# Kernel tuning notes

Measured on AMD Instinct MI355X. Metric: run time of the kernel, lower is better.

The kernel has to match this reference:

```python
"""Hybrid parallel-branch decoder trunk: DEPTH post-norm (DeepNorm) layers.

Each layer reads the residual stream x (B, S, D) and applies ONE combined input
projection whose columns are partitioned among four parallel branches plus the
merge gates:
  A: causal multi-scale pooling mixer (windows 2/4/8/16, cumulative-sum form)
  B: gated linear attention (GLA, low-rank data-dependent decay, chunked)
  C: sliding-window (128) grouped-query attention with per-head sinks and
     partial rotary (first quarter of each head, theta 500000), banded blocks
  D: cross-attention (4 heads) into 256 memory tokens mem (B, 256, D)
Each branch output is multiplied by its own SiLU gate path, projected to D,
scaled by a per-channel sigmoid merge gate, summed, passed through one output
projection, and x <- LayerNorm(alpha * x + out).
Inputs: x (B,S,D) f32, mem (B,256,D) f32, positions (B,S) int32, weights.
Output: (B, S, D).
"""
import jax, jax.numpy as jnp
from jax import lax
import numpy as np

D_MODEL = 4096
BATCH = 2
SEQ = 4096
DEPTH = 2

MEM_LEN = 256
N_BRANCH = 4
BRANCH_WIDTH = D_MODEL // 4
POOL_WINDOWS = (2, 4, 8, 16)
POOL_GROUP = BRANCH_WIDTH // 4
GLA_HEADS = 4
GLA_DK = BRANCH_WIDTH // 2
GLA_DV = BRANCH_WIDTH
GLA_HEAD_DK = GLA_DK // GLA_HEADS
GLA_HEAD_DV = GLA_DV // GLA_HEADS
GLA_RANK = 16
GLA_TAU = 16.0
GLA_CHUNK = 64
SWA_HEAD_DIM = 64
SWA_Q_HEADS = BRANCH_WIDTH // SWA_HEAD_DIM
SWA_KV_HEADS = SWA_Q_HEADS // 8
SWA_GROUP = SWA_Q_HEADS // SWA_KV_HEADS
SWA_KV_WIDTH = SWA_KV_HEADS * SWA_HEAD_DIM
WINDOW = 128
SWA_BLOCK = 128
ROPE_THETA = 500000.0
ROPE_DIM = SWA_HEAD_DIM // 4
XA_HEADS = 4
XA_HEAD_DIM = BRANCH_WIDTH // XA_HEADS
LN_EPS = 1e-5
DEEPNORM_ALPHA = (2 * DEPTH) ** 0.25
DEEPNORM_BETA = (8 * DEPTH) ** -0.25

IN_SPLITS = (
    BRANCH_WIDTH, BRANCH_WIDTH,
    GLA_DK, GLA_DK, GLA_DV, GLA_DV, GLA_RANK,
    BRANCH_WIDTH, SWA_KV_WIDTH, SWA_KV_WIDTH, BRANCH_WIDTH,
    BRANCH_WIDTH, BRANCH_WIDTH,
    N_BRANCH * D_MODEL,
)
D_IN = sum(IN_SPLITS)


def _split_points():
    return [int(v) for v in np.cumsum(IN_SPLITS)[:-1]]


def layer_norm(x, g, b):
    xf = x.astype(jnp.float32)
    mu = jnp.mean(xf, axis=-1, keepdims=True)
    var = jnp.mean(jnp.square(xf - mu), axis=-1, keepdims=True)
    y = (xf - mu) * lax.rsqrt(var + LN_EPS) * g.astype(jnp.float32) + b.astype(jnp.float32)
    return y.astype(x.dtype)


def rope_partial(x, positions):
    half = ROPE_DIM // 2
    inv_freq = ROPE_THETA ** (-jnp.arange(0, ROPE_DIM, 2, dtype=jnp.float32) / ROPE_DIM)
    ang = positions.astype(jnp.float32)[:, :, None] * inv_freq
    cos = jnp.cos(ang)[:, :, None, :]
    sin = jnp.sin(ang)[:, :, None, :]
    xf = x.astype(jnp.float32)
    x1, x2, rest = xf[..., :half], xf[..., half:ROPE_DIM], xf[..., ROPE_DIM:]
    out = jnp.concatenate([x1 * cos - x2 * sin, x2 * cos + x1 * sin, rest], axis=-1)
    return out.astype(x.dtype)


def pool_mixer(u, w_pool, pool_scale):
    S = u.shape[1]
    t = jnp.arange(S)
    outs = []
    for gi, w in enumerate(POOL_WINDOWS):
        ug = u[..., gi * POOL_GROUP:(gi + 1) * POOL_GROUP].astype(jnp.float32)
        c = jnp.cumsum(ug, axis=1)
        c_lag = jnp.pad(c, ((0, 0), (w, 0), (0, 0)))[:, :S]
        cnt = jnp.minimum(t + 1, w).astype(jnp.float32)[None, :, None]
        pooled = (c - c_lag) / cnt - ug
        outs.append(jnp.einsum('bsc,cd->bsd', pooled.astype(u.dtype), w_pool[gi]))
    return jnp.concatenate(outs, axis=-1) * pool_scale


def gla_mixer(q, k, v, lr, w_gla_up, b_gla, gla_norm):
    B, S, _ = q.shape
    C = GLA_CHUNK
    n = S // C
    log_a = jax.nn.log_sigmoid((lr @ w_gla_up + b_gla).astype(jnp.float32)) / GLA_TAU

    def to_chunks(a, hd):
        return a.astype(jnp.float32).reshape(B, n, C, GLA_HEADS, hd).transpose(1, 0, 3, 2, 4)

    qc = to_chunks(q, GLA_HEAD_DK) * (GLA_HEAD_DK ** -0.5)
    kc = to_chunks(k, GLA_HEAD_DK)
    vc = to_chunks(v, GLA_HEAD_DV)
    gc = to_chunks(log_a, GLA_HEAD_DK)
    tri = jnp.tril(jnp.ones((C, C), dtype=bool))

    def step(state, inp):
        qb, kb, vb, gb = inp
        b = jnp.cumsum(gb, axis=2)
        o_inter = jnp.einsum('bhcd,bhde->bhce', qb * jnp.exp(b), state)
        diff = b[:, :, :, None, :] - b[:, :, None, :, :]
        diff = jnp.where(tri[None, None, :, :, None], diff, -jnp.inf)
        attn = jnp.sum(qb[:, :, :, None, :] * kb[:, :, None, :, :] * jnp.exp(diff), axis=-1)
        o_intra = jnp.einsum('bhij,bhje->bhie', attn, vb)
        b_last = b[:, :, -1:, :]
        k_dec = kb * jnp.exp(b_last - b)
        state = jnp.exp(b_last[:, :, 0, :])[..., None] * state + jnp.einsum('bhcd,bhce->bhde', k_dec, vb)
        return state, o_inter + o_intra

    state0 = jnp.zeros((B, GLA_HEADS, GLA_HEAD_DK, GLA_HEAD_DV), jnp.float32)
    _, o = lax.scan(step, state0, (qc, kc, vc, gc))
    o = o.transpose(1, 0, 3, 2, 4).reshape(B, S, GLA_HEADS, GLA_HEAD_DV)
    o = o * lax.rsqrt(jnp.mean(jnp.square(o), axis=-1, keepdims=True) + LN_EPS)
    o = o.reshape(B, S, GLA_DV) * gla_norm.astype(jnp.float32)
    return o.astype(q.dtype)


def swa_mixer(q, k, v, positions, sinks):
    B, S, _ = q.shape
    nb = S // SWA_BLOCK
    q = rope_partial(q.reshape(B, S, SWA_Q_HEADS, SWA_HEAD_DIM), positions) * (SWA_HEAD_DIM ** -0.5)
    k = rope_partial(k.reshape(B, S, SWA_KV_HEADS, SWA_HEAD_DIM), positions)
    v = v.reshape(B, S, SWA_KV_HEADS, SWA_HEAD_DIM)
    qb = q.reshape(B, nb, SWA_BLOCK, SWA_KV_HEADS, SWA_GROUP, SWA_HEAD_DIM)

    def band(a):
        ap = jnp.pad(a, ((0, 0), (SWA_BLOCK, 0), (0, 0), (0, 0)))
        ap = ap.reshape(B, nb + 1, SWA_BLOCK, SWA_KV_HEADS, SWA_HEAD_DIM)
        return jnp.concatenate([ap[:, :-1], ap[:, 1:]], axis=2)

    kb, vb = band(k), band(v)
    s = jnp.einsum('bnqkgd,bnskd->bnkgqs', qb, kb).astype(jnp.float32)
    qi = jnp.arange(SWA_BLOCK)
    sj = jnp.arange(2 * SWA_BLOCK)
    blk = jnp.arange(nb)
    diff = qi[:, None] + SWA_BLOCK - sj[None, :]
    key_abs = blk[:, None] * SWA_BLOCK - SWA_BLOCK + sj[None, :]
    valid = ((diff >= 0) & (diff < WINDOW))[None, :, :] & (key_abs >= 0)[:, None, :]
    s = jnp.where(valid[None, :, None, None, :, :], s, -jnp.inf)
    sink = sinks.astype(jnp.float32).reshape(SWA_KV_HEADS, SWA_GROUP)[None, None, :, :, None, None]
    sink = jnp.broadcast_to(sink, s.shape[:-1] + (1,))
    p = jax.nn.softmax(jnp.concatenate([s, sink], axis=-1), axis=-1)[..., :-1]
    o = jnp.einsum('bnkgqs,bnskd->bnqkgd', p.astype(vb.dtype), vb)
    return o.reshape(B, S, BRANCH_WIDTH)


def mem_attn(q, mem, w_mem_kv):
    B, S, _ = q.shape
    M = mem.shape[1]
    mkv = mem @ w_mem_kv
    mk = mkv[..., :BRANCH_WIDTH].reshape(B, M, XA_HEADS, XA_HEAD_DIM)
    mv = mkv[..., BRANCH_WIDTH:].reshape(B, M, XA_HEADS, XA_HEAD_DIM)
    qh = q.reshape(B, S, XA_HEADS, XA_HEAD_DIM)
    s = jnp.einsum('bshd,bmhd->bhsm', qh, mk).astype(jnp.float32) * (XA_HEAD_DIM ** -0.5)
    p = jax.nn.softmax(s, axis=-1)
    o = jnp.einsum('bhsm,bmhd->bshd', p.astype(mv.dtype), mv)
    return o.reshape(B, S, BRANCH_WIDTH)


def hybrid_layer(x, mem, positions, w_in, w_pool, pool_scale, w_gla_up, b_gla, gla_norm,
                 sinks, w_mem_kv, w_branch, w_out, ln_g, ln_b):
    h = x @ w_in
    (pool_u, pool_g, gq, gk, gv, gg, glr, sq, sk, sv, sg, xq, xg, mg) = jnp.split(h, _split_points(), axis=-1)
    o_pool = pool_mixer(pool_u, w_pool, pool_scale) * jax.nn.silu(pool_g)
    o_gla = gla_mixer(gq, gk, gv, glr, w_gla_up, b_gla, gla_norm) * jax.nn.silu(gg)
    o_swa = swa_mixer(sq, sk, sv, positions, sinks) * jax.nn.silu(sg)
    o_mem = mem_attn(xq, mem, w_mem_kv) * jax.nn.silu(xg)
    branches = (o_pool, o_gla, o_swa, o_mem)
    y = None
    for bi in range(N_BRANCH):
        gate = jax.nn.sigmoid(mg[..., bi * D_MODEL:(bi + 1) * D_MODEL])
        term = gate * (branches[bi] @ w_branch[bi])
        y = term if y is None else y + term
    out = y @ w_out
    return layer_norm(DEEPNORM_ALPHA * x + out, ln_g, ln_b)


def setup_inputs(seed: int = 0) -> dict:
    key = jax.random.key(seed)
    ks = jax.random.split(key, 16)
    f32 = jnp.float32
    x = jax.random.normal(ks[0], (BATCH, SEQ, D_MODEL), f32)
    mem = jax.random.normal(ks[1], (BATCH, MEM_LEN, D_MODEL), f32)
    offset = jax.random.randint(ks[2], (BATCH, 1), 0, 1024, dtype=jnp.int32)
    positions = (offset + jnp.arange(SEQ, dtype=jnp.int32)[None, :]).astype(jnp.int32)
    w_in = jax.random.normal(ks[3], (DEPTH, D_MODEL, D_IN), f32) * D_MODEL ** -0.5
    w_pool = jax.random.normal(ks[4], (DEPTH, len(POOL_WINDOWS), POOL_GROUP, POOL_GROUP), f32) * POOL_GROUP ** -0.5
    pool_scale = 1.0 + 0.02 * jax.random.normal(ks[5], (DEPTH, BRANCH_WIDTH), f32)
    w_gla_up = jax.random.normal(ks[6], (DEPTH, GLA_RANK, GLA_DK), f32) * GLA_RANK ** -0.5
    b_gla = 0.01 * jax.random.normal(ks[7], (DEPTH, GLA_DK), f32)
    gla_norm = 1.0 + 0.02 * jax.random.normal(ks[8], (DEPTH, GLA_DV), f32)
    sinks = 0.5 * jax.random.normal(ks[9], (DEPTH, SWA_Q_HEADS), f32)
    w_mem_kv = jax.random.normal(ks[10], (DEPTH, D_MODEL, 2 * BRANCH_WIDTH), f32) * D_MODEL ** -0.5
    w_branch = jax.random.normal(ks[11], (DEPTH, N_BRANCH, BRANCH_WIDTH, D_MODEL), f32) * (BRANCH_WIDTH ** -0.5 * DEEPNORM_BETA)
    w_out = jax.random.normal(ks[12], (DEPTH, D_MODEL, D_MODEL), f32) * (D_MODEL ** -0.5 * DEEPNORM_BETA)
    ln_g = 1.0 + 0.02 * jax.random.normal(ks[13], (DEPTH, D_MODEL), f32)
    ln_b = 0.02 * jax.random.normal(ks[14], (DEPTH, D_MODEL), f32)
    return {"x": x, "mem": mem, "positions": positions, "w_in": w_in, "w_pool": w_pool,
            "pool_scale": pool_scale, "w_gla_up": w_gla_up, "b_gla": b_gla, "gla_norm": gla_norm,
            "sinks": sinks, "w_mem_kv": w_mem_kv, "w_branch": w_branch, "w_out": w_out,
            "ln_g": ln_g, "ln_b": ln_b}


def reference(x, mem, positions, w_in, w_pool, pool_scale, w_gla_up, b_gla, gla_norm,
              sinks, w_mem_kv, w_branch, w_out, ln_g, ln_b):
    for l in range(DEPTH):
        x = hybrid_layer(x, mem, positions, w_in[l], w_pool[l], pool_scale[l], w_gla_up[l],
                         b_gla[l], gla_norm[l], sinks[l], w_mem_kv[l], w_branch[l], w_out[l],
                         ln_g[l], ln_b[l])
    return x
```

## Files before the change

### kernel.hip

```cpp
#include <hip/hip_runtime.h>
#include <cstdio>
#include <cstdint>

#ifndef F8ASM1
#define F8ASM1 0
#endif
#ifndef F8NB
#define F8NB 1
#endif
#ifndef MK_PER_PHASE
#define MK_PER_PHASE 0
#endif

#define DI __device__ __forceinline__
#define LAS __attribute__((address_space(3)))
#define GAS __attribute__((address_space(1)))
typedef unsigned short bf16;
typedef short bf16x8 __attribute__((ext_vector_type(8)));
typedef short s16x4 __attribute__((ext_vector_type(4)));
typedef short v4i16_t __attribute__((ext_vector_type(4)));
typedef float f32x4 __attribute__((ext_vector_type(4)));
typedef float f32x2 __attribute__((ext_vector_type(2)));
typedef unsigned u32x4 __attribute__((ext_vector_type(4)));
typedef unsigned u32x2 __attribute__((ext_vector_type(2)));
// ... 398 lines not shown
        return w == 0 ? MEMB + (size_t)u.pm * TSTEP : WKV + (size_t)lx * 2048 * 4096 * 2 + (size_t)(1024 + u.pm * 256) * 4096 * 2;
    }
    DI const char* bbase(const pg8::Unit& u) const {
        if (u.gi == 0) return WT + (size_t)u.pn * TSTEP;
        const int lx = (u.gi - 1) >> 1, w = (u.gi - 1) & 1;
        return w == 0 ? WKV + (size_t)lx * 2048 * 4096 * 2 + (size_t)u.pn * TSTEP : MEMB + (size_t)u.pn * TSTEP;
    }
};

DI int win_src_col(int n) { return n < 5120 ? n : (n < C_LR ? n + 16 : (n < C_LR + 16 ? n - C_LR + 5120 : -1)); }
template <bool WIN> DI void transpose_item(const float* W, size_t ldw, bf16* WT, size_t ldt, int k0, int n0, int kd0, LAS float* scr, int lane) {
    const int nn = lane & 31; int sc = n0 + nn; if (WIN) sc = win_src_col(sc);
    const float* src = W + (size_t)(k0 + (lane >> 5)) * ldw + (sc < 0 ? 0 : sc);
    float v[32];
#pragma unroll
    for (int i = 0; i < 32; ++i) v[i] = src[(size_t)(2 * i) * ldw];
#pragma unroll
    for (int i = 0; i < 32; ++i) scr[(2 * i + (lane >> 5)) * 33 + nn] = (sc < 0) ? 0.f : v[i];
    LDS_WAIT();
    const int c = lane & 7;
#pragma unroll
    for (int j = 0; j < 4; ++j) { const int n = (lane >> 3) + 8 * j; const LAS float* s = scr + (8 * c) * 33 + n;
        u32x4 o; o.x = pk2(s[0 * 33], s[1 * 33]); o.y = pk2(s[2 * 33], s[3 * 33]); o.z = pk2(s[4 * 33], s[5 * 33]); o.w = pk2(s[6 * 33], s[7 * 33]);
        *(u32x4*)(WT + (size_t)(n0 + n) * ldt + kd0 + 8 * c) = o; }
    LDS_WAIT();
}
DI void transpose_item_f8(const float* W, size_t ldw, unsigned char* WT, size_t ldt, int k0, int n0, LAS float* scr, int lane) {
    const int nn = lane & 31; const int sc = win_src_col(n0 + nn);
    const float* src = W + (size_t)(k0 + (lane >> 5)) * ldw + sc;
#pragma unroll
    for (int h = 0; h < 2; ++h) {
        float v[32];
#pragma unroll
        for (int i = 0; i < 32; ++i) v[i] = src[(size_t)(64 * h + 2 * i) * ldw];
#pragma unroll
        for (int i = 0; i < 32; ++i) scr[(64 * h + 2 * i + (lane >> 5)) * 33 + nn] = v[i] * W8_SCALE;
    }
    LDS_WAIT();
    const int c = lane & 7;
#pragma unroll
    for (int j = 0; j < 4; ++j) { const int n = (lane >> 3) + 8 * j; const LAS float* s = scr + (16 * c) * 33 + n;
        u32x4 o; o.x = pk4_fp8(s[0 * 33], s[1 * 33], s[2 * 33], s[3 * 33]); o.y = pk4_fp8(s[4 * 33], s[5 * 33], s[6 * 33], s[7 * 33]);
        o.z = pk4_fp8(s[8 * 33], s[9 * 33], s[10 * 33], s[11 * 33]); o.w = pk4_fp8(s[12 * 33], s[13 * 33], s[14 * 33], s[15 * 33]);
        *(u32x4*)(WT + (size_t)(n0 - C_MG + n) * ldt + k0 + 16 * c) = o; }
    LDS_WAIT();
}
DI void prologue(const Frame& F, const float* x, const float* mem, const int* pos, const float* w_in, const float* w_pool, const float* w_mem_kv, const float* w_branch, const float* w_out) {
    LAS float* scr = (LAS float*)(F.lds + F.wave * 17408);
    const int gw = F.wg * NWAVES + F.wave, NGW = F.G * NWAVES, lane = F.lane;
    constexpr int I_IN = 64 * (NH / 32), I_KV = 64 * 64, I_BR = 16 * 128, I_OUT = 64 * 128, I_PL = 4 * 8;
    constexpr int NITEMS = 2 * I_IN + 2 * I_KV + 8 * I_BR + 2 * I_OUT + 8 * I_PL;
    for (int it = gw; it < NITEMS; it += NGW) {
        int r = it;
        if (r < 2 * I_IN) { const int l = r / I_IN; r -= l * I_IN; const int nb = r >> 6, kb = r & 63;
            if (nb * 32 >= C_MG && nb * 32 < C_LR) { if ((kb & 1) == 0) transpose_item_f8(w_in + (size_t)l * 4096 * D_IN, D_IN, wsp<unsigned char>(F, WS_W8) + (size_t)l * 16384 * 4096, 4096, kb * 64, nb * 32, scr, lane); }
            else transpose_item<true>(w_in + (size_t)l * 4096 * D_IN, D_IN, wsp<bf16>(F, WS_WINT) + (size_t)l * NH * 4096, 4096, kb * 64, nb * 32, kb * 64, scr, lane);
            continue; }
        r -= 2 * I_IN;
        if (r < 2 * I_KV) { const int l = r / I_KV; r -= l * I_KV; const int nb = r >> 6, kb = r & 63;
            transpose_item<false>(w_mem_kv + (size_t)l * 4096 * 2048, 2048, wsp<bf16>(F, WS_WMKVT) + (size_t)l * 2048 * 4096, 4096, kb * 64, nb * 32, kb * 64, scr, lane); continue; }
        r -= 2 * I_KV;
        if (r < 8 * I_BR) { const int lb = r / I_BR; r -= lb * I_BR; const int l = lb >> 2, bi = lb & 3; const int nb = r >> 4, kb = r & 15;
            transpose_item<false>(w_branch + (size_t)lb * 1024 * 4096, 4096, wsp<bf16>(F, WS_WBRT) + (size_t)l * 4096 * 4096, 4096, kb * 64, nb * 32, bi * 1024 + kb * 64, scr, lane); continue; }
        r -= 8 * I_BR;
        if (r < 2 * I_OUT) { const int l = r / I_OUT; r -= l * I_OUT; const int nb = r >> 6, kb = r & 63;
            transpose_item<false>(w_out + (size_t)l * 4096 * 4096, 4096, wsp<bf16>(F, WS_WOUTT) + (size_t)l * 4096 * 4096, 4096, kb * 64, nb * 32, kb * 64, scr, lane); continue; }
        r -= 2 * I_OUT;
        { const int lg = r / I_PL; r -= lg * I_PL; const int nb = r >> 2, kb = r & 3;
            transpose_item<false>(w_pool + (size_t)lg * 256 * 256, 256, wsp<bf16>(F, WS_WPOOLT) + (size_t)lg * 256 * 256, 256, kb * 64, nb * 32, kb * 64, scr, lane); }
    }
    const size_t gt = (size_t)F.wg * NTHR + F.tid, GT = (size_t)F.G * NTHR;
    { const f32x4* xs = (const f32x4*)x; u32x4* xd = wsp<u32x4>(F, WS_XB);
      u32x2* x8 = wsp<u32x2>(F, WS_X8);
      for (size_t i = gt; i < (size_t)MTOK * DM / 8; i += GT) { const f32x4 a = xs[2 * i], b = xs[2 * i + 1]; u32x4 o; o.x = pk2(a.x, a.y); o.y = pk2(a.z, a.w); o.z = pk2(b.x, b.y); o.w = pk2(b.z, b.w); xd[i] = o;
          u32x2 q; q.x = pk4_fp8(a.x * X8_SCALE, a.y * X8_SCALE, a.z * X8_SCALE, a.w * X8_SCALE); q.y = pk4_fp8(b.x * X8_SCALE, b.y * X8_SCALE, b.z * X8_SCALE, b.w * X8_SCALE); x8[i] = q; }
      const f32x4* ms = (const f32x4*)mem; u32x4* md = wsp<u32x4>(F, WS_MEMB);
      for (size_t i = gt; i < (size_t)BATCH * MEMLEN * DM / 8; i += GT) { const f32x4 a = ms[2 * i], b = ms[2 * i + 1]; u32x4 o; o.x = pk2(a.x, a.y); o.y = pk2(a.z, a.w); o.z = pk2(b.x, b.y); o.w = pk2(b.z, b.w); md[i] = o; } }
    { f32x2* rt = wsp<f32x2>(F, WS_ROPE);
      for (size_t i = gt; i < (size_t)MTOK * 8; i += GT) { const int t = (int)(i >> 3), fi = (int)(i & 7);
          const float inv = (float)pow(500000.0, -(double)fi / 8.0); const float ang = (float)pos[t] * inv;
          rt[i] = (f32x2){cosf(ang), sinf(ang)}; } }
}

DI float logsigmoid_f(float z) { return fminf(z, 0.f) - log1pf(expf(-fabsf(z))); }

DI void gla_a_unit(const Frame& F, int l, int unit, const float* w_gla_up, const float* b_gla) {
    const int bh = unit >> 6, c = unit & 63, b = bh >> 2, h = bh & 3, t0 = b * SEQ + c * 64, tid = F.tid, lane = F.lane, wave = F.wave;
    const bf16* H = wsp<bf16>(F, WS_H);
    LAS float* lrs = (LAS float*)(F.lds);
    LAS float* bcs = (LAS float*)(F.lds + 4096);
    LAS float* seg = (LAS float*)(F.lds + 36864);
    LAS bf16* kds = (LAS bf16*)(F.lds + 40960);
    LAS bf16* vs = (LAS bf16*)(F.lds + 59392);
    constexpr int LDK = 136, LDV = 264;
    __syncthreads();
    if (tid < 128) { const int j = tid >> 1, hf = tid & 1; const u32x4 w = *(const u32x4*)(H + (size_t)(t0 + j) * NH + C_LR + 8 * hf); float f[8]; unpack8(w, f);
#pragma unroll
        for (int i = 0; i < 8; ++i) lrs[j * 16 + 8 * hf + i] = f[i]; }
    for (int p = tid; p < 64 * 32; p += NTHR) { const int j = p >> 5, ch = p & 31; *(LAS u32x4*)(vs + j * LDV + 8 * ch) = *(const u32x4*)(H + (size_t)(t0 + j) * NH + C_GV + h * 256 + 8 * ch); }
    __syncthreads();
    const int d = tid & 127, sg = tid >> 7;
    { float w[16];
#pragma unroll
      for (int r = 0; r < 16; ++r) w[r] = w_gla_up[(size_t)l * 16 * 512 + r * 512 + h * 128 + d];
      const float bg = b_gla[l * 512 + h * 128 + d]; float run = 0.f;
      for (int jj = 0; jj < 16; ++jj) { const int j = sg * 16 + jj; float z = bg;
#pragma unroll
          for (int r = 0; r < 16; ++r) z += lrs[j * 16 + r] * w[r];
          run += logsigmoid_f(z) * (1.0f / 16.0f); bcs[j * 128 + d] = run; }
      seg[sg * 128 + d] = run; }
    __syncthreads();
    { float pre = 0.f;
      for (int s = 0; s < sg; ++s) pre += seg[s * 128 + d];
      float* GB = wsp<float>(F, WS_GB);
      for (int jj = 0; jj < 16; ++jj) { const int j = sg * 16 + jj; const float v = bcs[j * 128 + d] + pre; bcs[j * 128 + d] = v; GB[(size_t)(t0 + j) * 512 + h * 128 + d] = v; }
      if (sg == 3) wsp<float>(F, WS_DEC)[(size_t)unit * 128 + d] = expf(bcs[63 * 128 + d]); }
    __syncthreads();
    for (int p = tid; p < 64 * 16; p += NTHR) { const int j = p >> 4, ch = p & 15; const u32x4 w = *(const u32x4*)(H + (size_t)(t0 + j) * NH + C_GK + h * 128 + 8 * ch); float f[8]; unpack8(w, f);
#pragma unroll
        for (int i = 0; i < 8; ++i) f[i] *= expf(bcs[63 * 128 + 8 * ch + i] - bcs[j * 128 + 8 * ch + i]);
        *(LAS u32x4*)(kds + j * LDK + 8 * ch) = pack8(f); }
    __syncthreads();
    f32x4 acc[2][8];
#pragma unroll
    for (int a = 0; a < 2; ++a)
#pragma unroll
        for (int n = 0; n < 8; ++n) acc[a][n] = (f32x4){0.f, 0.f, 0.f, 0.f};
#pragma unroll
    for (int ks = 0; ks < 2; ++ks) {
        bf16x8 af[2];
#pragma unroll
        for (int a = 0; a < 2; ++a) af[a] = frag_tr(vs, LDV, 32 * ks, 32 * wave + 16 * a, lane);
#pragma unroll
        for (int n = 0; n < 8; ++n) { const bf16x8 bfr = frag_tr(kds, LDK, 32 * ks, 16 * n, lane);
#pragma unroll
            for (int a = 0; a < 2; ++a) acc[a][n] = mma16(af[a], bfr, acc[a][n]); }
    }
    float* U = wsp<float>(F, WS_GU) + (size_t)unit * 256 * 128;
#pragma unroll
    for (int a = 0; a < 2; ++a)
#pragma unroll
        for (int n = 0; n < 8; ++n)
#pragma unroll
            for (int r = 0; r < 4; ++r) U[(size_t)(32 * wave + 16 * a + 4 * (lane >> 4) + r) * 128 + 16 * n + (lane & 15)] = acc[a][n][r];
}

DI void gla_scan(const Frame& F) {
    const float* U = wsp<float>(F, WS_GU); const float* DEC = wsp<float>(F, WS_DEC); unsigned* S = wsp<unsigned>(F, WS_GS);
    const int gt = F.wg * NTHR + F.tid, GT = F.G * NTHR;
    for (int it = gt; it < 8 * 256 * 64; it += GT) {
        const int bh = it >> 14, r = it & 16383, e = r >> 6, dp = r & 63;
        float s0 = 0.f, s1 = 0.f;
#pragma unroll 8
        for (int c = 0; c < 64; ++c) { const size_t un = (size_t)bh * 64 + c; const size_t o = (un * 256 + e) * 128 + 2 * dp;
            const f32x2 u = *(const f32x2*)(U + o); const f32x2 dc = *(const f32x2*)(DEC + un * 128 + 2 * dp);
            S[o >> 1] = pk2(s0, s1); s0 = dc.x * s0 + u.x; s1 = dc.y * s1 + u.y; }
    }
}

DI void gla_c_unit(const Frame& F, int l, int unit, const float* gla_norm) {
    const int bh = unit >> 6, c = unit & 63, b = bh >> 2, h = bh & 3, t0 = b * SEQ + c * 64, tid = F.tid, lane = F.lane, wave = F.wave;
    const bf16* H = wsp<bf16>(F, WS_H);
    LAS bf16* qs = (LAS bf16*)(F.lds);
    LAS bf16* ks = (LAS bf16*)(F.lds + 17408);
    LAS bf16* vs = (LAS bf16*)(F.lds + 34816);
    LAS bf16* ps = (LAS bf16*)(F.lds + 68608);
    LAS float* red = (LAS float*)(F.lds + 77824);
    constexpr int LDK = 136, LDV = 264, LDP = 72;
    __syncthreads();
    const float* GB = wsp<float>(F, WS_GB);
    for (int p = tid; p < 64 * 16; p += NTHR) { const int j = p >> 4, ch = p & 15;
        const u32x4 qw = *(const u32x4*)(H + (size_t)(t0 + j) * NH + C_GQ + h * 128 + 8 * ch); const u32x4 kw = *(const u32x4*)(H + (size_t)(t0 + j) * NH + C_GK + h * 128 + 8 * ch);
        const f32x4 b0 = *(const f32x4*)(GB + (size_t)(t0 + j) * 512 + h * 128 + 8 * ch), b1 = *(const f32x4*)(GB + (size_t)(t0 + j) * 512 + h * 128 + 8 * ch + 4);
        float q[8], k[8]; unpack8(qw, q); unpack8(kw, k); const float bb[8] = {b0.x, b0.y, b0.z, b0.w, b1.x, b1.y, b1.z, b1.w};
#pragma unroll
        for (int i = 0; i < 8; ++i) { const float eb = expf(bb[i]); q[i] *= eb * 0.08838834764831845f; k[i] *= expf(-bb[i]); }
        *(LAS u32x4*)(qs + j * LDK + 8 * ch) = pack8(q); *(LAS u32x4*)(ks + j * LDK + 8 * ch) = pack8(k); }
    for (int p = tid; p < 64 * 32; p += NTHR) { const int j = p >> 5, ch = p & 31; *(LAS u32x4*)(vs + j * LDV + 8 * ch) = *(const u32x4*)(H + (size_t)(t0 + j) * NH + C_GV + h * 256 + 8 * ch); }
    __syncthreads();
    { const int it = wave >> 1; f32x4 sa[2] = {(f32x4){0.f, 0.f, 0.f, 0.f}, (f32x4){0.f, 0.f, 0.f, 0.f}};
#pragma unroll
      for (int kk = 0; kk < 4; ++kk) { const bf16x8 qa = frag_lds(qs, LDK, 16 * it, 32 * kk, lane);
#pragma unroll
          for (int jj = 0; jj < 2; ++jj) sa[jj] = mma16(qa, frag_lds(ks, LDK, 16 * (2 * (wave & 1) + jj), 32 * kk, lane), sa[jj]); }
#pragma unroll
      for (int jj = 0; jj < 2; ++jj)
#pragma unroll
          for (int r = 0; r < 4; ++r) { const int i = 16 * it + 4 * (lane >> 4) + r, j = 16 * (2 * (wave & 1) + jj) + (lane & 15);
              ps[i * LDP + j] = (bf16)f2bf(j <= i ? sa[jj][r] : 0.f); } }
    __syncthreads();
    f32x4 acc[2][4];
#pragma unroll
    for (int a = 0; a < 2; ++a)
#pragma unroll
        for (int n = 0; n < 4; ++n) acc[a][n] = (f32x4){0.f, 0.f, 0.f, 0.f};
    const bf16* St = wsp<bf16>(F, WS_GS) + (size_t)unit * 256 * 128;
#pragma unroll
    for (int kk = 0; kk < 4; ++kk) { bf16x8 af[2];
#pragma unroll
        for (int a = 0; a < 2; ++a) af[a] = frag_glb(St, 128, 32 * wave + 16 * a, 32 * kk, lane);
#pragma unroll
        for (int n = 0; n < 4; ++n) { const bf16x8 bq = frag_lds(qs, LDK, 16 * n, 32 * kk, lane);
#pragma unroll
            for (int a = 0; a < 2; ++a) acc[a][n] = mma16(af[a], bq, acc[a][n]); } }
#pragma unroll
    for (int kk = 0; kk < 2; ++kk) { bf16x8 af[2];
#pragma unroll
        for (int a = 0; a < 2; ++a) af[a] = frag_tr(vs, LDV, 32 * kk, 32 * wave + 16 * a, lane);
#pragma unroll
        for (int n = 0; n < 4; ++n) { const bf16x8 bp = frag_lds(ps, LDP, 16 * n, 32 * kk, lane);
#pragma unroll
            for (int a = 0; a < 2; ++a) acc[a][n] = mma16(af[a], bp, acc[a][n]); } }
#pragma unroll
    for (int n = 0; n < 4; ++n) { float s = 0.f;
#pragma unroll
        for (int a = 0; a < 2; ++a)
#pragma unroll
            for (int r = 0; r < 4; ++r) s += acc[a][n][r] * acc[a][n][r];
        s += __shfl_xor(s, 16); s += __shfl_xor(s, 32);
        if (lane < 16) red[wave * 64 + 16 * n + lane] = s; }
    __syncthreads();
    bf16* OB = wsp<bf16>(F, WS_OB);
#pragma unroll
    for (int n = 0; n < 4; ++n) { const int i = 16 * n + (lane & 15); float tot = 0.f;
#pragma unroll
        for (int w = 0; w < 8; ++w) tot += red[w * 64 + i];
        const float rs = 1.0f / sqrtf(tot * (1.0f / 256.0f) + LN_EPS);
#pragma unroll
        for (int a = 0; a < 2; ++a) { const int e = 32 * wave + 16 * a + 4 * (lane >> 4);
            const f32x4 gn = *(const f32x4*)(gla_norm + l * 1024 + h * 256 + e);
            const u32x2 gw = *(const u32x2*)(H + (size_t)(t0 + i) * NH + C_GG + h * 256 + e);
            const float g0 = bf2f(gw.x & 0xffffu), g1 = bf2f(gw.x >> 16), g2 = bf2f(gw.y & 0xffffu), g3 = bf2f(gw.y >> 16);
            u32x2 o; o.x = pk2(acc[a][n][0] * rs * gn.x * g0, acc[a][n][1] * rs * gn.y * g1); o.y = pk2(acc[a][n][2] * rs * gn.z * g2, acc[a][n][3] * rs * gn.w * g3);
            *(u32x2*)(OB + (size_t)(t0 + i) * DM + 1024 + h * 256 + e) = o; } }
}

DI void pool_unit(const Frame& F, int l, int unit, const float* pool_scale) {
    const int gi = unit & 3, tt = unit >> 2, t0 = tt * 64, tid = F.tid, lane = F.lane, wave = F.wave, w = 2 << gi;
    const bf16* H = wsp<bf16>(F, WS_H);
    LAS bf16* pl = (LAS bf16*)(F.lds);
    constexpr int LDP = 264;
    __syncthreads();
    for (int p = tid; p < 64 * 32; p += NTHR) { const int j = p >> 5, ch = p & 31, t = t0 + j, ts = t & (SEQ - 1);
        const int cnt = (ts + 1 < w) ? ts + 1 : w; float a[8];
#pragma unroll
        for (int i = 0; i < 8; ++i) a[i] = 0.f;
        float u0[8];
        for (int s = 0; s < cnt; ++s) { const u32x4 x = *(const u32x4*)(H + (size_t)(t - s) * NH + C_PU + gi * 256 + 8 * ch); float f[8]; unpack8(x, f);
#pragma unroll
            for (int i = 0; i < 8; ++i) { a[i] += f[i]; if (s == 0) u0[i] = f[i]; } }
        const float ic = 1.0f / (float)cnt;
#pragma unroll
        for (int i = 0; i < 8; ++i) a[i] = a[i] * ic - u0[i];
        *(LAS u32x4*)(pl + j * LDP + 8 * ch) = pack8(a); }
    __syncthreads();
    const bf16* WP = wsp<bf16>(F, WS_WPOOLT) + (size_t)(l * 4 + gi) * 256 * 256;
    f32x4 acc[2][4];
#pragma unroll
    for (int a = 0; a < 2; ++a)
// ... 17 lines not shown
            const float g0 = bf2f(gw.x & 0xffffu), g1 = bf2f(gw.x >> 16), g2 = bf2f(gw.y & 0xffffu), g3 = bf2f(gw.y >> 16);
            u32x2 o; o.x = pk2(acc[a][n][0] * sc.x * g0, acc[a][n][1] * sc.y * g1); o.y = pk2(acc[a][n][2] * sc.z * g2, acc[a][n][3] * sc.w * g3);
            *(u32x2*)(OB + (size_t)t * DM + dd) = o; } }
}

DI void swa_unit(const Frame& F, int l, int unit, const float* sinks) {
    const int n = unit & 31, hq = (unit >> 5) & 15, b = unit >> 9, kvh = hq >> 3, tid = F.tid, lane = F.lane, wave = F.wave;
    const int tq0 = b * SEQ + n * 128, tk0 = tq0 - 128;
    const bf16* H = wsp<bf16>(F, WS_H); const f32x2* RT = wsp<f32x2>(F, WS_ROPE);
    constexpr int LD = 72, LDPW = 168;
    LAS bf16* qs = (LAS bf16*)(F.lds);
    LAS bf16* ks = (LAS bf16*)(F.lds + 18432);
    LAS bf16* vs = (LAS bf16*)(F.lds + 57600);
    LAS bf16* pw = (LAS bf16*)(F.lds + 96768) + wave * 16 * LDPW;
    __syncthreads();
    for (int p = tid; p < 128 * 4; p += NTHR) { const int i = p >> 2, ch = p & 3; const bf16* src = H + (size_t)(tq0 + i) * NH + C_SQ + hq * 64 + 16 * ch;
        float f[16]; { float a[8], c[8]; unpack8(*(const u32x4*)src, a); unpack8(*(const u32x4*)(src + 8), c);
#pragma unroll
            for (int j = 0; j < 8; ++j) { f[j] = a[j]; f[8 + j] = c[j]; } }
        if (ch == 0) {
#pragma unroll
            for (int j = 0; j < 8; ++j) { const f32x2 cs = RT[(size_t)(tq0 + i) * 8 + j]; const float x1 = f[j], x2 = f[8 + j]; f[j] = x1 * cs.x - x2 * cs.y; f[8 + j] = x2 * cs.x + x1 * cs.y; } }
        float o0[8], o1[8];
#pragma unroll
        for (int j = 0; j < 8; ++j) { o0[j] = f[j] * 0.125f; o1[j] = f[8 + j] * 0.125f; }
        *(LAS u32x4*)(qs + i * LD + 16 * ch) = pack8(o0); *(LAS u32x4*)(qs + i * LD + 16 * ch + 8) = pack8(o1); }
    for (int p = tid; p < 272 * 4; p += NTHR) { const int j = p >> 2, ch = p & 3; const bool ok = (j < 256) && (n > 0 || j >= 128);
        u32x4 k0 = (u32x4){0u, 0u, 0u, 0u}, k1 = k0, v0 = k0, v1 = k0;
        if (ok) { const bf16* ksrc = H + (size_t)(tk0 + j) * NH + C_SK + kvh * 64 + 16 * ch; const bf16* vsrc = H + (size_t)(tk0 + j) * NH + C_SV + kvh * 64 + 16 * ch;
            k0 = *(const u32x4*)ksrc; k1 = *(const u32x4*)(ksrc + 8); v0 = *(const u32x4*)vsrc; v1 = *(const u32x4*)(vsrc + 8);
            if (ch == 0) { float a[8], c[8]; unpack8(k0, a); unpack8(k1, c);
#pragma unroll
                for (int jj = 0; jj < 8; ++jj) { const f32x2 cs = RT[(size_t)(tk0 + j) * 8 + jj]; const float x1 = a[jj], x2 = c[jj]; a[jj] = x1 * cs.x - x2 * cs.y; c[jj] = x2 * cs.x + x1 * cs.y; }
                k0 = pack8(a); k1 = pack8(c); } }
        *(LAS u32x4*)(ks + j * LD + 16 * ch) = k0; *(LAS u32x4*)(ks + j * LD + 16 * ch + 8) = k1;
        *(LAS u32x4*)(vs + j * LD + 16 * ch) = v0; *(LAS u32x4*)(vs + j * LD + 16 * ch + 8) = v1; }
    __syncthreads();
    const int qi = 16 * wave + (lane & 15);
    bf16x8 qf[2];
#pragma unroll
    for (int s = 0; s < 2; ++s) qf[s] = frag_lds(qs, LD, 16 * wave, 32 * s, lane);
    f32x4 sc[10];
#pragma unroll
    for (int jt = 0; jt < 10; ++jt) { sc[jt] = (f32x4){0.f, 0.f, 0.f, 0.f};
#pragma unroll
        for (int s = 0; s < 2; ++s) sc[jt] = mma16(frag_lds(ks, LD, 16 * (wave + jt), 32 * s, lane), qf[s], sc[jt]); }
    const float sink = sinks[l * 16 + hq];
    float mx = sink;
#pragma unroll
    for (int jt = 0; jt < 10; ++jt)
#pragma unroll
        for (int r = 0; r < 4; ++r) { const int kj = 16 * (wave + jt) + 4 * (lane >> 4) + r; const bool ok = (kj > qi) && (kj <= qi + 128) && (n > 0 || kj >= 128);
            sc[jt][r] = ok ? sc[jt][r] : -INFINITY; mx = fmaxf(mx, sc[jt][r]); }
    mx = fmaxf(mx, __shfl_xor(mx, 16)); mx = fmaxf(mx, __shfl_xor(mx, 32));
    float sum = 0.f;
#pragma unroll
    for (int jt = 0; jt < 10; ++jt)
#pragma unroll
        for (int r = 0; r < 4; ++r) { const float p = expf(sc[jt][r] - mx); sc[jt][r] = p; sum += p; }
    sum += __shfl_xor(sum, 16); sum += __shfl_xor(sum, 32);
    const float inv = 1.0f / (sum + expf(sink - mx));
#pragma unroll
    for (int jt = 0; jt < 10; ++jt) { u32x2 o; o.x = pk2(sc[jt][0] * inv, sc[jt][1] * inv); o.y = pk2(sc[jt][2] * inv, sc[jt][3] * inv);
        *(LAS u32x2*)(pw + (lane & 15) * LDPW + 16 * jt + 4 * (lane >> 4)) = o; }
    LDS_WAIT();
    f32x4 oa[4];
#pragma unroll
    for (int dt = 0; dt < 4; ++dt) oa[dt] = (f32x4){0.f, 0.f, 0.f, 0.f};
#pragma unroll
    for (int s = 0; s < 5; ++s) { const bf16x8 pf = frag_lds(pw, LDPW, 0, 32 * s, lane);
#pragma unroll
        for (int dt = 0; dt < 4; ++dt) oa[dt] = mma16(frag_tr(vs, LD, 16 * wave + 32 * s, 16 * dt, lane), pf, oa[dt]); }
    bf16* OB = wsp<bf16>(F, WS_OB);
    { const int t = tq0 + qi;
#pragma unroll
      for (int dt = 0; dt < 4; ++dt) { const int dd = hq * 64 + 16 * dt + 4 * (lane >> 4);
          const u32x2 gw = *(const u32x2*)(H + (size_t)t * NH + C_SG + dd);
          const float g0 = bf2f(gw.x & 0xffffu), g1 = bf2f(gw.x >> 16), g2 = bf2f(gw.y & 0xffffu), g3 = bf2f(gw.y >> 16);
          u32x2 o; o.x = pk2(oa[dt][0] * g0, oa[dt][1] * g1); o.y = pk2(oa[dt][2] * g2, oa[dt][3] * g3);
          *(u32x2*)(OB + (size_t)t * DM + 2048 + dd) = o; } }
}

DI void mem_unit(const Frame& F, int l, int unit) {
    const int n = unit & 31, hx = (unit >> 5) & 3, b = unit >> 7, lane = F.lane, wave = F.wave;
    const int tq0 = b * SEQ + n * 128 + 16 * wave;
    const bf16* H = wsp<bf16>(F, WS_H);
    const bf16* MK = wsp<bf16>(F, WS_MK) + (size_t)l * 512 * 1024 + (size_t)b * 256 * 1024 + hx * 256;
    const bf16* MVT = wsp<bf16>(F, WS_MVT) + (size_t)l * 1024 * 512 + (size_t)hx * 256 * 512 + b * 256;
    constexpr int LDPW = 264;
    LAS bf16* pw = (LAS bf16*)(F.lds) + wave * 16 * LDPW;
    __syncthreads();
    bf16x8 qf[8];
#pragma unroll
    for (int s = 0; s < 8; ++s) qf[s] = frag_glb(H + C_XQ + hx * 256, NH, tq0, 32 * s, lane);
    f32x4 sc[16];
#pragma unroll
    for (int jt = 0; jt < 16; ++jt) { sc[jt] = (f32x4){0.f, 0.f, 0.f, 0.f};
#pragma unroll
        for (int s = 0; s < 8; ++s) sc[jt] = mma16(frag_glb(MK, 1024, 16 * jt, 32 * s, lane), qf[s], sc[jt]); }
    float mx = -INFINITY;
#pragma unroll
    for (int jt = 0; jt < 16; ++jt)
#pragma unroll
        for (int r = 0; r < 4; ++r) { sc[jt][r] *= 0.0625f; mx = fmaxf(mx, sc[jt][r]); }
    mx = fmaxf(mx, __shfl_xor(mx, 16)); mx = fmaxf(mx, __shfl_xor(mx, 32));
    float sum = 0.f;
#pragma unroll
    for (int jt = 0; jt < 16; ++jt)
#pragma unroll
        for (int r = 0; r < 4; ++r) { const float p = expf(sc[jt][r] - mx); sc[jt][r] = p; sum += p; }
    sum += __shfl_xor(sum, 16); sum += __shfl_xor(sum, 32);
    const float inv = 1.0f / sum;
#pragma unroll
    for (int jt = 0; jt < 16; ++jt) { u32x2 o; o.x = pk2(sc[jt][0] * inv, sc[jt][1] * inv); o.y = pk2(sc[jt][2] * inv, sc[jt][3] * inv);
        *(LAS u32x2*)(pw + (lane & 15) * LDPW + 16 * jt + 4 * (lane >> 4)) = o; }
    LDS_WAIT();
    bf16x8 pf[8];
#pragma unroll
    for (int s = 0; s < 8; ++s) pf[s] = frag_lds(pw, LDPW, 0, 32 * s, lane);
    bf16* OB = wsp<bf16>(F, WS_OB); const int t = tq0 + (lane & 15);
#pragma unroll 4
    for (int dt = 0; dt < 16; ++dt) { f32x4 oa = (f32x4){0.f, 0.f, 0.f, 0.f};
#pragma unroll
        for (int s = 0; s < 8; ++s) oa = mma16(frag_glb(MVT, 512, 16 * dt, 32 * s, lane), pf[s], oa);
        const int dd = hx * 256 + 16 * dt + 4 * (lane >> 4);
        const u32x2 gw = *(const u32x2*)(H + (size_t)t * NH + C_XG + dd);
        const float g0 = bf2f(gw.x & 0xffffu), g1 = bf2f(gw.x >> 16), g2 = bf2f(gw.y & 0xffffu), g3 = bf2f(gw.y >> 16);
        u32x2 o; o.x = pk2(oa[0] * g0, oa[1] * g1); o.y = pk2(oa[2] * g2, oa[3] * g3);
        *(u32x2*)(OB + (size_t)t * DM + 3072 + dd) = o; }
}

DI void ln_phase(const Frame& F, int l, const float* ln_g, const float* ln_b) {
    const int gw = F.wg * NWAVES + F.wave, NGW = F.G * NWAVES, lane = F.lane;
    const float* g = ln_g + l * DM; const float* bb = ln_b + l * DM;
    for (int m = gw; m < MTOK; m += NGW) {
        f32x4* row = (f32x4*)(F.out + (size_t)m * DM) + lane; const f32x4* zrow = (const f32x4*)(wsp<float>(F, WS_Z) + (size_t)m * DM) + lane;
        f32x4 v[16]; float s = 0.f;
#pragma unroll
        for (int j = 0; j < 16; ++j) { v[j] = zrow[64 * j]; s += (v[j].x + v[j].y) + (v[j].z + v[j].w); }
        const float mean = wave_sum(s) * (1.f / DM); float s2 = 0.f;
#pragma unroll
        for (int j = 0; j < 16; ++j) { v[j] = v[j] - mean; s2 += (v[j].x * v[j].x + v[j].y * v[j].y) + (v[j].z * v[j].z + v[j].w * v[j].w); }
        const float rstd = 1.f / sqrtf(wave_sum(s2) * (1.f / DM) + LN_EPS);
        u32x2* xb = (u32x2*)(wsp<bf16>(F, WS_XB) + (size_t)m * DM) + lane; unsigned* x8 = (unsigned*)(wsp<unsigned char>(F, WS_X8) + (size_t)m * DM) + lane;
#pragma unroll
        for (int j = 0; j < 16; ++j) { const f32x4 gg = *((const f32x4*)g + lane + 64 * j), be = *((const f32x4*)bb + lane + 64 * j);
            const f32x4 o = v[j] * rstd * gg + be; row[64 * j] = o;
            if (l + 1 < DEPTH) { u32x2 w; w.x = pk2(o.x, o.y); w.y = pk2(o.z, o.w); xb[64 * j] = w; x8[64 * j] = pk4_fp8(o.x * X8_SCALE, o.y * X8_SCALE, o.z * X8_SCALE, o.w * X8_SCALE); } }
    }
}

struct Args { const void* in[15]; float* out; unsigned char* ws; int ph_lo, ph_hi; };
constexpr int PH_PER_LAYER = 7, N_PHASES = 1 + PH_PER_LAYER * DEPTH;
#define IN(k) (lo <= (k) && (k) < hi)
#ifndef PH_MASK
#define PH_MASK 0xffff
#endif
#define PHM(b) ((PH_MASK >> (b)) & 1)
#ifndef REP_MASK
#define REP_MASK 0
#endif
#define REPS(b) (((REP_MASK >> (b)) & 1) ? 2 : 1)
#define SEAM(k) do { if (IN(k) && IN((k) + 1)) xcd_barrier(bar); } while (0)
template <int l> DI void layer_body(const Frame& F, const Args& args, const int lo, const int hi, const XcdBarrier& bar) {
        const int p0 = 1 + PH_PER_LAYER * l;
        if (PHM(1) && IN(p0)) { {
            SchedInProj S; S.G = F.G; S.c = F.wg; S.n_extra = (l == 0) ? 32 : 0; S.XB = (const char*)(F.ws + WS_XB); S.WT = (const char*)(F.ws + WS_WINT) + (size_t)l * NH * 4096 * 2;
            S.MEMB = (const char*)(F.ws + WS_MEMB); S.WKV = (const char*)(F.ws + WS_WMKVT);
            EpiH E{wsp<bf16>(F, WS_H), wsp<bf16>(F, WS_MK), wsp<bf16>(F, WS_MVT)};
            pg8::gemm_phase<EpiH, SchedInProj, 2, true>(F.lds, 4096, S, E);
            pg8::SchedStatic S8; S8.nM = 32; S8.nN = 64 * (2 / F8NB); S8.G = F.G; S8.c = F.wg; S8.A = (const char*)(F.ws + WS_X8); S8.B = (const char*)(F.ws + WS_W8) + (size_t)l * 16384 * 4096;
            S8.astep = (size_t)256 * 4096; S8.bstep = (size_t)(128 * F8NB) * 4096;
            EpiMG<F8NB> E8{wsp<bf16>(F, WS_H)};
            pg8::gemm_phase<EpiMG<F8NB>, pg8::SchedStatic, F8NB, (F8NB == 2), true>(F.lds, 2048, S8, E8);
        }
        if (REPS(1) == 2) {
            SchedInProj S; S.G = F.G; S.c = F.wg; S.n_extra = (l == 0) ? 32 : 0; S.XB = (const char*)(F.ws + WS_XB); S.WT = (const char*)(F.ws + WS_WINT) + (size_t)l * NH * 4096 * 2;
            S.MEMB = (const char*)(F.ws + WS_MEMB); S.WKV = (const char*)(F.ws + WS_WMKVT);
            EpiH E{wsp<bf16>(F, WS_H), wsp<bf16>(F, WS_MK), wsp<bf16>(F, WS_MVT)};
            pg8::gemm_phase<EpiH, SchedInProj, 2, true>(F.lds, 4096, S, E);
            pg8::SchedStatic S8; S8.nM = 32; S8.nN = 64 * (2 / F8NB); S8.G = F.G; S8.c = F.wg; S8.A = (const char*)(F.ws + WS_X8); S8.B = (const char*)(F.ws + WS_W8) + (size_t)l * 16384 * 4096;
            S8.astep = (size_t)256 * 4096; S8.bstep = (size_t)(128 * F8NB) * 4096;
            EpiMG<F8NB> E8{wsp<bf16>(F, WS_H)};
            pg8::gemm_phase<EpiMG<F8NB>, pg8::SchedStatic, F8NB, (F8NB == 2), true>(F.lds, 2048, S8, E8);
        } }
        SEAM(p0);
        if (PHM(2) && IN(p0 + 1)) for (int rep = 0; rep < REPS(2); ++rep) { for (int u = F.wg; u < 512; u += F.G) gla_a_unit(F, l, u, (const float*)args.in[6], (const float*)args.in[7]); }
        SEAM(p0 + 1);
        if (PHM(3) && IN(p0 + 2)) for (int rep = 0; rep < REPS(3); ++rep) { gla_scan(F); }
        SEAM(p0 + 2);
        if (PHM(4) && IN(p0 + 3)) for (int rep = 0; rep < REPS(4); ++rep) {
            for (int u = F.wg; u < 512; u += F.G) gla_c_unit(F, l, u, (const float*)args.in[8]);
            for (int u = F.wg; u < 512; u += F.G) pool_unit(F, l, u, (const float*)args.in[5]);
            for (int u = F.wg; u < 1024; u += F.G) swa_unit(F, l, u, (const float*)args.in[9]);
            for (int u = F.wg; u < 256; u += F.G) mem_unit(F, l, u);
            __syncthreads();
        }
        SEAM(p0 + 3);
        if (PHM(5) && IN(p0 + 4)) { {
            pg8::SchedStatic S; S.nM = 32; S.nN = 32; S.G = F.G; S.c = F.wg; S.A = (const char*)(F.ws + WS_OB); S.B = (const char*)(F.ws + WS_WBRT) + (size_t)l * 4096 * 4096 * 2;
            S.astep = (size_t)256 * 4096 * 2; S.bstep = (size_t)128 * 4096 * 2;
            EpiGate E{wsp<bf16>(F, WS_H), wsp<bf16>(F, WS_YB)};
            pg8::gemm_phase<EpiGate, pg8::SchedStatic, 1, false>(F.lds, 4096, S, E);
        }
        if (REPS(5) == 2) {
            pg8::SchedStatic S; S.nM = 32; S.nN = 32; S.G = F.G; S.c = F.wg; S.A = (const char*)(F.ws + WS_OB); S.B = (const char*)(F.ws + WS_WBRT) + (size_t)l * 4096 * 4096 * 2;
            S.astep = (size_t)256 * 4096 * 2; S.bstep = (size_t)128 * 4096 * 2;
            EpiGate E{wsp<bf16>(F, WS_H), wsp<bf16>(F, WS_YB)};
            pg8::gemm_phase<EpiGate, pg8::SchedStatic, 1, false>(F.lds, 4096, S, E);
        } }
        SEAM(p0 + 4);
        if (PHM(6) && IN(p0 + 5)) { {
            pg8::SchedStatic S; S.nM = 32; S.nN = 16; S.G = F.G; S.c = F.wg; S.A = (const char*)(F.ws + WS_YB); S.B = (const char*)(F.ws + WS_WOUTT) + (size_t)l * 4096 * 4096 * 2;
            S.astep = (size_t)256 * 4096 * 2; S.bstep = (size_t)256 * 4096 * 2;
            EpiRes E{l == 0 ? (const float*)args.in[0] : (const float*)F.out, wsp<float>(F, WS_Z)};
            pg8::gemm_phase<EpiRes, pg8::SchedStatic, 2, true>(F.lds, 4096, S, E);
        }
        if (REPS(6) == 2) {
            pg8::SchedStatic S; S.nM = 32; S.nN = 16; S.G = F.G; S.c = F.wg; S.A = (const char*)(F.ws + WS_YB); S.B = (const char*)(F.ws + WS_WOUTT) + (size_t)l * 4096 * 4096 * 2;
            S.astep = (size_t)256 * 4096 * 2; S.bstep = (size_t)256 * 4096 * 2;
            EpiRes E{l == 0 ? (const float*)args.in[0] : (const float*)F.out, wsp<float>(F, WS_Z)};
            pg8::gemm_phase<EpiRes, pg8::SchedStatic, 2, true>(F.lds, 4096, S, E);
        } }
        SEAM(p0 + 5);
        if (PHM(7) && IN(p0 + 6)) for (int rep = 0; rep < REPS(7); ++rep) { ln_phase(F, l, (const float*)args.in[13], (const float*)args.in[14]); }
        SEAM(p0 + 6);
}


__global__ void __launch_bounds__(NTHR, 2) mk_fwd(Args args) {
    extern __shared__ __attribute__((aligned(16))) unsigned char lds_raw[];
    Frame F;
    F.lds = (LAS unsigned char*)lds_raw;
    F.tid = threadIdx.x; F.lane = F.tid & 63; F.wave = __builtin_amdgcn_readfirstlane(F.tid >> 6); F.G = gridDim.x; F.wg = blockIdx.x;
    F.out = args.out; F.ws = args.ws;
    volatile LAS unsigned* MISC = (volatile LAS unsigned*)(F.lds + MISC_OFF);
    for (int u = F.tid; u < (LDS_BYTES - LDSCTL_OFF) / 4; u += NTHR) ((LAS unsigned*)(F.lds + LDSCTL_OFF))[u] = 0u;
    __syncthreads();
    unsigned* barw = (unsigned*)(F.ws + WS_CTL) + CW_BAR;
    XcdBarrier bar; bar.bar = barw; bar.x = 0; bar.st = nullptr;
    const int lo = args.ph_lo, hi = args.ph_hi;
    if (hi - lo > 1) bar = xcd_barrier_post(barw, MISC + 8);

    if (PHM(0) && IN(0)) for (int rep = 0; rep < REPS(0); ++rep) { prologue(F, (const float*)args.in[0], (const float*)args.in[1], (const int*)args.in[2], (const float*)args.in[3], (const float*)args.in[4], (const float*)args.in[10], (const float*)args.in[11], (const float*)args.in[12]); }
    SEAM(0);
    layer_body<0>(F, args, lo, hi, bar);
    layer_body<1>(F, args, lo, hi, bar);
#undef IN
#undef SEAM
}

extern "C" void kernel_launch(void* const* d_in, const int* in_sizes, int n_in, void* d_out, int out_size, void* d_ws, size_t ws_size, hipStream_t stream) {
    static int grid = 0;
    if (grid == 0) {
        if (n_in != 15 || out_size != MTOK * DM || ws_size < WS_END) { fprintf(stderr, "kernel_launch: unexpected sizes (n_in %d, out %d, ws %zu); nothing launched\n", n_in, out_size, ws_size); grid = -1; return; }
        int dev = 0, cus = 0, per_cu = 0;
        if (hipGetDevice(&dev) != hipSuccess || hipDeviceGetAttribute(&cus, hipDeviceAttributeMultiprocessorCount, dev) != hipSuccess) { grid = -1; return; }
        if (hipFuncSetAttribute((const void*)mk_fwd, hipFuncAttributeMaxDynamicSharedMemorySize, LDS_BYTES) != hipSuccess) { fprintf(stderr, "kernel_launch: hipFuncSetAttribute failed\n"); grid = -1; return; }
        if (hipOccupancyMaxActiveBlocksPerMultiprocessor(&per_cu, (const void*)mk_fwd, NTHR, LDS_BYTES) != hipSuccess || per_cu < 1) fprintf(stderr, "kernel_launch: occupancy query says %d\n", per_cu);
        (void)hipGetLastError();
        grid = cus;
    }
    if (grid < 0) return;
    (void)hipMemsetAsync((char*)d_ws + WS_CTL, 0, CTL_ZERO_BYTES, stream);
    Args a{};
    for (int i = 0; i < 15; ++i) a.in[i] = d_in[i];
    a.out = (float*)d_out; a.ws = (unsigned char*)d_ws;
#if MK_PER_PHASE
    for (int p = 0; p < N_PHASES; ++p) { a.ph_lo = p; a.ph_hi = p + 1; hipLaunchKernelGGL(mk_fwd, dim3(grid), dim3(NTHR), LDS_BYTES, stream, a); }
#else
    a.ph_lo = 0; a.ph_hi = N_PHASES;
    hipLaunchKernelGGL(mk_fwd, dim3(grid), dim3(NTHR), LDS_BYTES, stream, a);
#endif
}
```

Baseline: 4.402 ms.

## Stage cross-attention memory K/V in LDS and use fast exp/log intrinsics

The cross-attention unit now copies the 256-token memory K tile, and later the V^T tile, into shared memory cooperatively. Before, each wave pulled its MMA fragments directly from global memory. The softmax probabilities are packed straight into register B-fragments instead of round-tripping through LDS. Separately, the exp and log calls in the GLA units and the softmax are replaced by hardware exp2/log intrinsics, trading some accuracy for fewer instructions. Per-branch repetition hooks (REPS(8..11)) are also added around the branch loops for profiling.

```diff
diff --git a/kernel.hip b/kernel.hip
--- a/kernel.hip
+++ b/kernel.hip
@@ -504,7 +504,8 @@
           rt[i] = (f32x2){cosf(ang), sinf(ang)}; } }
 }
 
-DI float logsigmoid_f(float z) { return fminf(z, 0.f) - log1pf(expf(-fabsf(z))); }
+DI float fexp(float x) { return __builtin_amdgcn_exp2f(x * 1.44269504089f); }
+DI float logsigmoid_f(float z) { return fminf(z, 0.f) - 0.69314718056f * __builtin_amdgcn_logf(1.0f + fexp(-fabsf(z))); }
 
 DI void gla_a_unit(const Frame& F, int l, int unit, const float* w_gla_up, const float* b_gla) {
     const int bh = unit >> 6, c = unit & 63, b = bh >> 2, h = bh & 3, t0 = b * SEQ + c * 64, tid = F.tid, lane = F.lane, wave = F.wave;
@@ -540,7 +541,7 @@
     __syncthreads();
     for (int p = tid; p < 64 * 16; p += NTHR) { const int j = p >> 4, ch = p & 15; const u32x4 w = *(const u32x4*)(H + (size_t)(t0 + j) * NH + C_GK + h * 128 + 8 * ch); float f[8]; unpack8(w, f);
 #pragma unroll
-        for (int i = 0; i < 8; ++i) f[i] *= expf(bcs[63 * 128 + 8 * ch + i] - bcs[j * 128 + 8 * ch + i]);
+        for (int i = 0; i < 8; ++i) f[i] *= fexp(bcs[63 * 128 + 8 * ch + i] - bcs[j * 128 + 8 * ch + i]);
         *(LAS u32x4*)(kds + j * LDK + 8 * ch) = pack8(f); }
     __syncthreads();
     f32x4 acc[2][8];
@@ -596,7 +597,7 @@
         const f32x4 b0 = *(const f32x4*)(GB + (size_t)(t0 + j) * 512 + h * 128 + 8 * ch), b1 = *(const f32x4*)(GB + (size_t)(t0 + j) * 512 + h * 128 + 8 * ch + 4);
         float q[8], k[8]; unpack8(qw, q); unpack8(kw, k); const float bb[8] = {b0.x, b0.y, b0.z, b0.w, b1.x, b1.y, b1.z, b1.w};
 #pragma unroll
-        for (int i = 0; i < 8; ++i) { const float eb = expf(bb[i]); q[i] *= eb * 0.08838834764831845f; k[i] *= expf(-bb[i]); }
+        for (int i = 0; i < 8; ++i) { const float eb = fexp(bb[i]); q[i] *= eb * 0.08838834764831845f; k[i] *= fexp(-bb[i]); }
         *(LAS u32x4*)(qs + j * LDK + 8 * ch) = pack8(q); *(LAS u32x4*)(ks + j * LDK + 8 * ch) = pack8(k); }
     for (int p = tid; p < 64 * 32; p += NTHR) { const int j = p >> 5, ch = p & 31; *(LAS u32x4*)(vs + j * LDV + 8 * ch) = *(const u32x4*)(H + (size_t)(t0 + j) * NH + C_GV + h * 256 + 8 * ch); }
     __syncthreads();
@@ -780,22 +781,31 @@
 }
 
 DI void mem_unit(const Frame& F, int l, int unit) {
-    const int n = unit & 31, hx = (unit >> 5) & 3, b = unit >> 7, lane = F.lane, wave = F.wave;
+    const int n = unit & 31, hx = (unit >> 5) & 3, b = unit >> 7, lane = F.lane, wave = F.wave, tid = F.tid;
     const int tq0 = b * SEQ + n * 128 + 16 * wave;
     const bf16* H = wsp<bf16>(F, WS_H);
     const bf16* MK = wsp<bf16>(F, WS_MK) + (size_t)l * 512 * 1024 + (size_t)b * 256 * 1024 + hx * 256;
     const bf16* MVT = wsp<bf16>(F, WS_MVT) + (size_t)l * 1024 * 512 + (size_t)hx * 256 * 512 + b * 256;
-    constexpr int LDPW = 264;
-    LAS bf16* pw = (LAS bf16*)(F.lds) + wave * 16 * LDPW;
-    __syncthreads();
+    constexpr int LDI = 264;
+    LAS bf16* img = (LAS bf16*)(F.lds);
+    __syncthreads();
+#pragma unroll 4
+    for (int p = tid; p < 256 * 32; p += NTHR) { const int r = p >> 5, ch = p & 31; *(LAS u32x4*)(img + r * LDI + 8 * ch) = *(const u32x4*)(MK + (size_t)r * 1024 + 8 * ch); }
     bf16x8 qf[8];
 #pragma unroll
     for (int s = 0; s < 8; ++s) qf[s] = frag_glb(H + C_XQ + hx * 256, NH, tq0, 32 * s, lane);
+    __syncthreads();
     f32x4 sc[16];
 #pragma unroll
     for (int jt = 0; jt < 16; ++jt) { sc[jt] = (f32x4){0.f, 0.f, 0.f, 0.f};
 #pragma unroll
-        for (int s = 0; s < 8; ++s) sc[jt] = mma16(frag_glb(MK, 1024, 16 * jt, 32 * s, lane), qf[s], sc[jt]); }
+        for (int s = 0; s < 8; ++s) sc[jt] = mma16(frag_lds(img, LDI, 16 * jt, 32 * s, lane), qf[s], sc[jt]);
+        if (jt & 1) __builtin_amdgcn_sched_barrier(0); }
+#pragma unroll
+    for (int jt = 0; jt < 16; ++jt) asm volatile("" : "+v"(sc[jt]));
+    __syncthreads();
+#pragma unroll 4
+    for (int p = tid; p < 256 * 32; p += NTHR) { const int r = p >> 5, ch = p & 31; *(LAS u32x4*)(img + r * LDI + 8 * ch) = *(const u32x4*)(MVT + (size_t)r * 512 + 8 * ch); }
     float mx = -INFINITY;
 #pragma unroll
     for (int jt = 0; jt < 16; ++jt)
@@ -806,21 +816,23 @@
 #pragma unroll
     for (int jt = 0; jt < 16; ++jt)
 #pragma unroll
-        for (int r = 0; r < 4; ++r) { const float p = expf(sc[jt][r] - mx); sc[jt][r] = p; sum += p; }
+        for (int r = 0; r < 4; ++r) { const float p = __builtin_amdgcn_exp2f((sc[jt][r] - mx) * 1.44269504089f); sc[jt][r] = p; sum += p; }
     sum += __shfl_xor(sum, 16); sum += __shfl_xor(sum, 32);
     const float inv = 1.0f / sum;
-#pragma unroll
-    for (int jt = 0; jt < 16; ++jt) { u32x2 o; o.x = pk2(sc[jt][0] * inv, sc[jt][1] * inv); o.y = pk2(sc[jt][2] * inv, sc[jt][3] * inv);
-        *(LAS u32x2*)(pw + (lane & 15) * LDPW + 16 * jt + 4 * (lane >> 4)) = o; }
-    LDS_WAIT();
-    bf16x8 pf[8];
-#pragma unroll
-    for (int s = 0; s < 8; ++s) pf[s] = frag_lds(pw, LDPW, 0, 32 * s, lane);
+    bf16x8 pb[8];
+#pragma unroll
+    for (int s = 0; s < 8; ++s) { u32x4 w; w.x = pk2(sc[2 * s][0] * inv, sc[2 * s][1] * inv); w.y = pk2(sc[2 * s][2] * inv, sc[2 * s][3] * inv);
+        w.z = pk2(sc[2 * s + 1][0] * inv, sc[2 * s + 1][1] * inv); w.w = pk2(sc[2 * s + 1][2] * inv, sc[2 * s + 1][3] * inv); pb[s] = __builtin_bit_cast(bf16x8, w); }
+    __syncthreads();
     bf16* OB = wsp<bf16>(F, WS_OB); const int t = tq0 + (lane & 15);
+    const LAS bf16* arow = img + (lane & 15) * LDI + 4 * (lane >> 4);
 #pragma unroll 4
     for (int dt = 0; dt < 16; ++dt) { f32x4 oa = (f32x4){0.f, 0.f, 0.f, 0.f};
 #pragma unroll
-        for (int s = 0; s < 8; ++s) oa = mma16(frag_glb(MVT, 512, 16 * dt, 32 * s, lane), pf[s], oa);
+        for (int s = 0; s < 8; ++s) { const u32x2 lo = *(const LAS u32x2*)(arow + 16 * dt * LDI + 32 * s), hi = *(const LAS u32x2*)(arow + 16 * dt * LDI + 32 * s + 16);
+            const u32x4 av = (u32x4){lo.x, lo.y, hi.x, hi.y};
+            oa = mma16(__builtin_bit_cast(bf16x8, av), pb[s], oa); }
+        __builtin_amdgcn_sched_barrier(0);
         const int dd = hx * 256 + 16 * dt + 4 * (lane >> 4);
         const u32x2 gw = *(const u32x2*)(H + (size_t)t * NH + C_XG + dd);
         const float g0 = bf2f(gw.x & 0xffffu), g1 = bf2f(gw.x >> 16), g2 = bf2f(gw.y & 0xffffu), g3 = bf2f(gw.y >> 16);
@@ -888,10 +900,10 @@
         if (PHM(3) && IN(p0 + 2)) for (int rep = 0; rep < REPS(3); ++rep) { gla_scan(F); }
         SEAM(p0 + 2);
         if (PHM(4) && IN(p0 + 3)) for (int rep = 0; rep < REPS(4); ++rep) {
-            for (int u = F.wg; u < 512; u += F.G) gla_c_unit(F, l, u, (const float*)args.in[8]);
-            for (int u = F.wg; u < 512; u += F.G) pool_unit(F, l, u, (const float*)args.in[5]);
-            for (int u = F.wg; u < 1024; u += F.G) swa_unit(F, l, u, (const float*)args.in[9]);
-            for (int u = F.wg; u < 256; u += F.G) mem_unit(F, l, u);
+            for (int r2 = 0; r2 < REPS(8); ++r2) for (int u = F.wg; u < 512; u += F.G) gla_c_unit(F, l, u, (const float*)args.in[8]);
+            for (int r2 = 0; r2 < REPS(9); ++r2) for (int u = F.wg; u < 512; u += F.G) pool_unit(F, l, u, (const float*)args.in[5]);
+            for (int r2 = 0; r2 < REPS(10); ++r2) for (int u = F.wg; u < 1024; u += F.G) swa_unit(F, l, u, (const float*)args.in[9]);
+            for (int r2 = 0; r2 < REPS(11); ++r2) for (int u = F.wg; u < 256; u += F.G) mem_unit(F, l, u);
             __syncthreads();
         }
         SEAM(p0 + 3);
```

Result: faster. 4.279 ms (-2.8%).
